# Optimization experiments

Hardware: AMD Instinct MI355X
Metric: run time of the kernel (lower is better)

The kernel has to match this reference:

```python
"""One layer of a bidirectional hybrid encoder trunk (macaron + parallel gated token mixers).

Inputs:
  x          (BATCH, SEQ, D_MODEL) float32 residual stream
  positions  (BATCH, SEQ) int32 absolute token positions (rotary phase)
  parameters stacked with a leading DEPTH axis (final_norm is (D_MODEL,)).
Output:
  (BATCH, SEQ, D_MODEL) float32

Per layer:
  h = h + 1/2 * SwiGLU(RMSNorm(h))                          # macaron half-step FFN (pre)
  n = RMSNorm(h); z = n @ W_in                               # one combined input projection
     z -> [c_q | c_kv | k_rope | u_ssm | gate_attn | gate_ssm]
  attn = MLA(c_q, c_kv, k_rope)  (bidirectional, rotary on decoupled dims)
  ssm  = GLU(GELU(S5_fwd(u) + S5_bwd(u) + D*u))               # bidirectional complex-diagonal SSM
  h = h + (sig(gate_attn)*attn@W_oa + sig(gate_ssm)*ssm@W_os) @ W_out
  h = h + 1/2 * SwiGLU(RMSNorm(h))                          # macaron half-step FFN (post)
out = RMSNorm(h)
"""
import math
import jax, jax.numpy as jnp
from jax import lax

D_MODEL = 1024
BATCH = 8
SEQ = 8192
DEPTH = 1

MLA_HEADS = 8
Q_LORA_RANK = 256
KV_LORA_RANK = 128
QK_NOPE_DIM = 64
QK_ROPE_DIM = 32
V_HEAD_DIM = 64
ROPE_THETA = 10000.0
Q_BLOCK = 128
SSM_GROUP = 16
SSM_GROUPS = 32
SSM_WIDTH = SSM_GROUP * SSM_GROUPS
SSM_STATE = 64
DT_MIN = 0.001
DT_MAX = 0.1
D_FF = 2816
FFN_RES = 0.5
EPS = 1e-6
MAX_POS_OFFSET = 4096

OFF_CQ = 0
OFF_CKV = OFF_CQ + Q_LORA_RANK
OFF_KR = OFF_CKV + KV_LORA_RANK
OFF_U = OFF_KR + QK_ROPE_DIM
OFF_GA = OFF_U + SSM_WIDTH
OFF_GS = OFF_GA + D_MODEL
IN_PROJ = OFF_GS + D_MODEL


def _rmsnorm(x, g):
    x32 = x.astype(jnp.float32)
    y = x32 * lax.rsqrt(jnp.mean(x32 * x32, axis=-1, keepdims=True) + EPS)
    return (y * g.astype(jnp.float32)).astype(x.dtype)


def _swiglu(x, w_gate, w_up, w_down):
    return (jax.nn.silu(x @ w_gate) * (x @ w_up)) @ w_down


def _rope_tables(positions):
    inv_freq = ROPE_THETA ** (-jnp.arange(0, QK_ROPE_DIM, 2, dtype=jnp.float32) / QK_ROPE_DIM)
    ang = positions.astype(jnp.float32)[..., None] * inv_freq
    return jnp.cos(ang), jnp.sin(ang)


def _apply_rope(t, cos, sin):
    half = t.shape[-1] // 2
    cos = cos.astype(t.dtype)
    sin = sin.astype(t.dtype)
    t1, t2 = t[..., :half], t[..., half:]
    return jnp.concatenate([t1 * cos - t2 * sin, t2 * cos + t1 * sin], axis=-1)


def _mla_attention(q_nope, q_rope, k_nope, k_rope, v):
    """Bidirectional MLA attention swept over 128-query blocks.
    q_nope (B,S,H,dn), q_rope (B,S,H,dr), k_nope (B,S,H,dn), k_rope (B,S,dr) shared, v (B,S,H,dv)."""
    b, s, h, _ = q_nope.shape
    dv = v.shape[-1]
    n_blk = s // Q_BLOCK
    scale = (QK_NOPE_DIM + QK_ROPE_DIM) ** -0.5

    def blocks(t):
        return t.reshape((b, n_blk, Q_BLOCK) + t.shape[2:]).swapaxes(0, 1)

    def attend(qs):
        qn, qr = qs
        sc = (jnp.einsum('bqhd,bkhd->bhqk', qn, k_nope)
              + jnp.einsum('bqhr,bkr->bhqk', qr, k_rope))
        p = jax.nn.softmax(sc.astype(jnp.float32) * scale, axis=-1).astype(v.dtype)
        return jnp.einsum('bhqk,bkhd->bqhd', p, v)

    o = lax.map(attend, (blocks(q_nope), blocks(q_rope)))
    return o.swapaxes(0, 1).reshape(b, s, h * dv)


def _ssm_direction(u, lam_re, lam_im, log_dt, b_re, b_im, c_re, c_im, reverse):
    """One direction of the grouped S5 layer, float32.
    u (S,B,G,I) real; lam (G,P); log_dt (G,); b (G,P,I); c (G,I,P). Returns Re(C h) (S,B,G,I)."""
    dt = jnp.exp(log_dt)[:, None]
    mag = jnp.exp(lam_re * dt)
    lb_re = mag * jnp.cos(lam_im * dt)
    lb_im = mag * jnp.sin(lam_im * dt)
    den = lam_re * lam_re + lam_im * lam_im
    nr = lb_re - 1.0
    k_re = (nr * lam_re + lb_im * lam_im) / den
    k_im = (lb_im * lam_re - nr * lam_im) / den
    bb_re = k_re[..., None] * b_re - k_im[..., None] * b_im
    bb_im = k_re[..., None] * b_im + k_im[..., None] * b_re
    x_re = jnp.einsum('sbgi,gpi->sbgp', u, bb_re)
    x_im = jnp.einsum('sbgi,gpi->sbgp', u, bb_im)
    seq = u.shape[0]
    a_re = jnp.broadcast_to(lb_re, (seq, 1) + lb_re.shape)
    a_im = jnp.broadcast_to(lb_im, (seq, 1) + lb_im.shape)

    def combine(e1, e2):
        ar1, ai1, xr1, xi1 = e1
        ar2, ai2, xr2, xi2 = e2
        ar = ar2 * ar1 - ai2 * ai1
        ai = ar2 * ai1 + ai2 * ar1
        xr = ar2 * xr1 - ai2 * xi1 + xr2
        xi = ar2 * xi1 + ai2 * xr1 + xi2
        return (ar, ai, xr, xi)

    _, _, h_re, h_im = lax.associative_scan(combine, (a_re, a_im, x_re, x_im),
                                            reverse=reverse, axis=0)
    return (jnp.einsum('sbgp,gip->sbgi', h_re, c_re)
            - jnp.einsum('sbgp,gip->sbgi', h_im, c_im))


def setup_inputs(seed: int = 0) -> dict:
    key = jax.random.key(seed)
    ks = iter(jax.random.split(key, 48))
    f32 = jnp.float32

    def nrm(shape, fan_in):
        return jax.random.normal(next(ks), shape, f32) * (fan_in ** -0.5)

    def gain(shape):
        return 1.0 + 0.02 * jax.random.normal(next(ks), shape, f32)

    L, D, G, P, I = DEPTH, D_MODEL, SSM_GROUPS, SSM_STATE, SSM_GROUP
    x = jax.random.normal(next(ks), (BATCH, SEQ, D), f32)
    offset = jax.random.randint(next(ks), (BATCH, 1), 0, MAX_POS_OFFSET, dtype=jnp.int32)
    positions = (jnp.arange(SEQ, dtype=jnp.int32)[None, :] + offset).astype(jnp.int32)

    n_idx = jnp.arange(P, dtype=f32)
    lam_re = -0.5 + 0.01 * jax.random.normal(next(ks), (L, 2, G, P), f32)
    lam_im = jnp.pi * n_idx + 0.01 * jax.random.normal(next(ks), (L, 2, G, P), f32)
    log_dt = jax.random.uniform(next(ks), (L, 2, G), f32,
                                minval=math.log(DT_MIN), maxval=math.log(DT_MAX))

    return {
        "x": x,
        "positions": positions,
        "ffn1_norm": gain((L, D)),
        "ffn1_w_gate": nrm((L, D, D_FF), D),
        "ffn1_w_up": nrm((L, D, D_FF), D),
        "ffn1_w_down": nrm((L, D_FF, D), D_FF),
        "mix_norm": gain((L, D)),
        "w_in": nrm((L, D, IN_PROJ), D),
        "q_norm": gain((L, Q_LORA_RANK)),
        "w_uq": nrm((L, Q_LORA_RANK, MLA_HEADS * (QK_NOPE_DIM + QK_ROPE_DIM)), Q_LORA_RANK),
        "kv_norm": gain((L, KV_LORA_RANK)),
        "w_ukv": nrm((L, KV_LORA_RANK, MLA_HEADS * (QK_NOPE_DIM + V_HEAD_DIM)), KV_LORA_RANK),
        "w_o_attn": nrm((L, MLA_HEADS * V_HEAD_DIM, D), MLA_HEADS * V_HEAD_DIM),
        "ssm_lambda_re": lam_re,
        "ssm_lambda_im": lam_im,
        "ssm_log_dt": log_dt,
        "ssm_b_re": nrm((L, 2, G, P, I), 2 * I),
        "ssm_b_im": nrm((L, 2, G, P, I), 2 * I),
        "ssm_c_re": nrm((L, 2, G, I, P), 2 * P),
        "ssm_c_im": nrm((L, 2, G, I, P), 2 * P),
        "ssm_d": jax.random.normal(next(ks), (L, SSM_WIDTH), f32),
        "w_glu": nrm((L, SSM_WIDTH, 2 * SSM_WIDTH), SSM_WIDTH),
        "b_glu": 0.01 * jax.random.normal(next(ks), (L, 2 * SSM_WIDTH), f32),
        "w_o_ssm": nrm((L, SSM_WIDTH, D), SSM_WIDTH),
        "w_out": nrm((L, D, D), D),
        "ffn2_norm": gain((L, D)),
        "ffn2_w_gate": nrm((L, D, D_FF), D),
        "ffn2_w_up": nrm((L, D, D_FF), D),
        "ffn2_w_down": nrm((L, D_FF, D), D_FF),
        "final_norm": gain((D,)),
    }


def reference(x, positions, ffn1_norm, ffn1_w_gate, ffn1_w_up, ffn1_w_down, mix_norm, w_in,
              q_norm, w_uq, kv_norm, w_ukv, w_o_attn, ssm_lambda_re, ssm_lambda_im,
              ssm_log_dt, ssm_b_re, ssm_b_im, ssm_c_re, ssm_c_im, ssm_d, w_glu, b_glu,
              w_o_ssm, w_out, ffn2_norm, ffn2_w_gate, ffn2_w_up, ffn2_w_down, final_norm):
    b, s, _ = x.shape
    f32 = jnp.float32
    cos, sin = _rope_tables(positions)
    h = x
    for l in range(DEPTH):
        h = h + FFN_RES * _swiglu(_rmsnorm(h, ffn1_norm[l]), ffn1_w_gate[l], ffn1_w_up[l], ffn1_w_down[l])

        n = _rmsnorm(h, mix_norm[l])
        z = n @ w_in[l]
        c_q = z[..., OFF_CQ:OFF_CKV]
        c_kv = z[..., OFF_CKV:OFF_KR]
        k_r = z[..., OFF_KR:OFF_U]
        u = z[..., OFF_U:OFF_GA]
        g_attn = z[..., OFF_GA:OFF_GS]
        g_ssm = z[..., OFF_GS:IN_PROJ]

        q = (_rmsnorm(c_q, q_norm[l]) @ w_uq[l]).reshape(b, s, MLA_HEADS, QK_NOPE_DIM + QK_ROPE_DIM)
        q_nope = q[..., :QK_NOPE_DIM]
        q_rope = _apply_rope(q[..., QK_NOPE_DIM:], cos[:, :, None, :], sin[:, :, None, :])
        kv = (_rmsnorm(c_kv, kv_norm[l]) @ w_ukv[l]).reshape(b, s, MLA_HEADS, QK_NOPE_DIM + V_HEAD_DIM)
        k_nope = kv[..., :QK_NOPE_DIM]
        v = kv[..., QK_NOPE_DIM:]
        k_rope = _apply_rope(k_r, cos, sin)
        attn = _mla_attention(q_nope, q_rope, k_nope, k_rope, v)

        u32 = u.astype(f32)
        ug = u32.reshape(b, s, SSM_GROUPS, SSM_GROUP).swapaxes(0, 1)
        y_dirs = []
        for direction, rev in ((0, False), (1, True)):
            y_dirs.append(_ssm_direction(
                ug,
                ssm_lambda_re[l, direction].astype(f32), ssm_lambda_im[l, direction].astype(f32),
                ssm_log_dt[l, direction].astype(f32),
                ssm_b_re[l, direction].astype(f32), ssm_b_im[l, direction].astype(f32),
                ssm_c_re[l, direction].astype(f32), ssm_c_im[l, direction].astype(f32),
                rev))
        y_ssm = (y_dirs[0] + y_dirs[1]).swapaxes(0, 1).reshape(b, s, SSM_WIDTH)
        y_ssm = (y_ssm + ssm_d[l].astype(f32) * u32).astype(x.dtype)
        glu = jax.nn.gelu(y_ssm) @ w_glu[l] + b_glu[l]
        ssm_out = glu[..., :SSM_WIDTH] * jax.nn.sigmoid(glu[..., SSM_WIDTH:])

        merged = (jax.nn.sigmoid(g_attn) * (attn @ w_o_attn[l])
                  + jax.nn.sigmoid(g_ssm) * (ssm_out @ w_o_ssm[l]))
        h = h + merged @ w_out[l]

        h = h + FFN_RES * _swiglu(_rmsnorm(h, ffn2_norm[l]), ffn2_w_gate[l], ffn2_w_up[l], ffn2_w_down[l])
    return _rmsnorm(h, final_norm)
```

## Files before the change

kernel.hip:

```cpp
#include <hip/hip_runtime.h>
#include <hip/hip_cooperative_groups.h>
#include <cstdio>
#include <cstdint>
namespace cg = cooperative_groups;

#define LAS __attribute__((address_space(3)))
#define DI __device__ __forceinline__
typedef unsigned short bf16_t;
typedef short bf16x8 __attribute__((ext_vector_type(8)));
typedef short s16x4 __attribute__((ext_vector_type(4)));
typedef float f32x2 __attribute__((ext_vector_type(2)));
typedef float f32x4 __attribute__((ext_vector_type(4)));
typedef float f32x16 __attribute__((ext_vector_type(16)));
typedef unsigned u32x2 __attribute__((ext_vector_type(2)));
typedef unsigned u32x4 __attribute__((ext_vector_type(4)));
typedef __bf16 bf16x2_t __attribute__((ext_vector_type(2)));

constexpr int NB = 8, SEQ = 8192, T = NB * SEQ, D = 1024, FF = 2816, NH = 8;
constexpr int NIN = 3072;
constexpr int CL = 32, NCH = SEQ / CL;
constexpr int MG = T / CL;
constexpr int KP = 768;
constexpr float EPS = 1e-6f;
constexpr float QSCALE = 0.14724438f;

constexpr size_t MiB = 1u << 20, QM = MiB / 4;
constexpr size_t O_WGU1 = 0, O_WD1 = 11 * MiB, O_WGU2 = O_WD1 + 22 * QM, O_WD2 = O_WGU2 + 11 * MiB, O_WIN = O_WD2 + 22 * QM;
constexpr size_t O_WUQ = O_WIN + 6 * MiB, O_WUK = O_WUQ + 2 * QM, O_WUV = O_WUK + QM, O_WOA = O_WUV + QM, O_WGLU = O_WOA + MiB, O_WOS = O_WGLU + MiB, O_WOUT = O_WOS + MiB;
constexpr size_t O_WST = O_WOUT + 2 * MiB, O_WSS2 = O_WST + 8 * MiB, O_KT = O_WSS2 + 24 * MiB, O_AL = O_KT + 2 * MiB, O_SSQ = O_AL + QM;
constexpr size_t O_ROPE = O_SSQ + 6 * QM, O_HB = O_ROPE + 8 * MiB, O_H = O_HB + 128 * MiB, O_ACT = O_H + 256 * MiB, O_R4 = O_ACT + 352 * MiB;
constexpr size_t O_CQ = O_ACT, O_CKV = O_CQ + 32 * MiB, O_KR = O_CKV + 16 * MiB, O_APACK = O_KR + 4 * MiB, O_Q = O_APACK + 96 * MiB, O_KN = O_Q + 96 * MiB;
constexpr size_t O_MG = O_Q, O_MRG = O_HB;
constexpr size_t O_VT = O_R4, O_SLOC = O_VT + 64 * MiB, O_ATTN = O_SLOC + 64 * MiB, O_END = O_ATTN + 64 * MiB, O_GY = O_VT, O_SO = O_SLOC;
static_assert(O_KN + 64 * MiB <= O_R4, "act overlay");
static_assert(O_END <= 1024 * MiB, "workspace");
static_assert(O_WIN == 33 * MiB && O_ROPE % 256 == 0 && O_HB % 256 == 0, "map");

DI unsigned pk2(float lo, float hi) { f32x2 v = {lo, hi}; bf16x2_t b = __builtin_convertvector(v, bf16x2_t); return __builtin_bit_cast(unsigned, b); }
DI float bflo(unsigned u) { return __builtin_bit_cast(float, u << 16); }
DI float bfhi(unsigned u) { return __builtin_bit_cast(float, u & 0xffff0000u); }
DI float sigm(float x) { return __builtin_amdgcn_rcpf(1.0f + __expf(-x)); }
DI float silu(float x) { return x * sigm(x); }
DI float gelu_tanh(float x) { const float z = 1.5957691216f * (x + 0.044715f * x * x * x); return x * sigm(z); }
DI float wave_sum(float v) {
#pragma unroll
    for (int o = 1; o < 64; o <<= 1) v += __shfl_xor(v, o);
    return v;
}
DI int lane_id() { int l; asm volatile("v_mbcnt_lo_u32_b32 %0, -1, 0\n\tv_mbcnt_hi_u32_b32 %0, -1, %0" : "=v"(l)); return l; }
DI float max3f(float a, float b, float c) { return __builtin_fmaxf(__builtin_fmaxf(a, b), c); }
DI u32x4 pack8(f32x4 a, f32x4 b) { u32x4 w; w.x = pk2(a[0], a[1]); w.y = pk2(a[2], a[3]); w.z = pk2(b[0], b[1]); w.w = pk2(b[2], b[3]); return w; }

namespace pg8 {
constexpr int BM = 256, BK = 64, HALF = 128, HTB = HALF * BK * 2, STAGE_BYTES = 8 * HTB, NXCD = 8, WGM = 8;
DI int lds_byte(int r, int c) { const int st = (r >> 4) * 2 + (c >> 5), rr = r & 15, cc = c & 31, ob = rr * 64 + cc * 2; return st * 1024 + (ob ^ (((ob >> 9) & 1) << 5)); }
DI void stage_rc(int b, int& R, int& C) { const int st = b / 1024, sb = b % 1024, swz = sb ^ (((sb >> 9) & 1) << 5); R = (st >> 1) * 16 + swz / 64; C = (st & 1) * 32 + (swz % 64) / 2; }
DI int perm32(int rho) { const int n = rho >> 4, i = rho & 15; return 8 * (i >> 2) + 4 * n + (i & 3); }

// ... 271 lines not shown
#pragma unroll 8
    for (int i = 0; i < 32; ++i) { const int kk = 2 * i + (lane >> 5); scr[kk * 33 + (lane & 31)] = f(k0 + kk, n0 + (lane & 31)); }
    asm volatile("s_waitcnt lgkmcnt(0)" ::: "memory");
    const int c = lane & 7;
#pragma unroll
    for (int j = 0; j < 4; ++j) { const int n = (lane >> 3) + 8 * j; const LAS float* s = scr + (8 * c) * 33 + n;
        u32x4 o; o.x = pk2(s[0 * 33], s[1 * 33]); o.y = pk2(s[2 * 33], s[3 * 33]); o.z = pk2(s[4 * 33], s[5 * 33]); o.w = pk2(s[6 * 33], s[7 * 33]);
        *(u32x4*)(WT + (size_t)(n0 + n) * K + k0 + 8 * c) = o; }
    asm volatile("s_waitcnt lgkmcnt(0)" ::: "memory");
}
struct FGateUp { const float *wg, *wu, *gain; DI float operator()(int k, int n) const { const int col = (n >> 8) * 128 + (n & 127); const long delta = (n & 128) ? ((const char*)wu - (const char*)wg) : 0l; const float* w = (const float*)((const char*)wg + delta); return w[(size_t)k * FF + col] * gain[k]; } };
struct FPlain { const float* w; int N; DI float operator()(int k, int n) const { return w[(size_t)k * N + n]; } };
struct FWin { const float *w, *gain; DI float operator()(int k, int n) const {
    int src;
    if (n < 384) src = n; else if (n < 416) { const int j = n - 384; src = 384 + (j & 1) * 16 + (j >> 1); } else if (n < 512) src = -1; else src = n - 96;
    return src < 0 ? 0.f : w[(size_t)k * 2976 + src] * gain[k]; } };
struct FWuq { const float *w, *gain; DI float operator()(int k, int n) const { const int h = n / 96, d = n % 96; int src = n; if (d >= 64) { const int j = d - 64; src = h * 96 + 64 + (j & 1) * 16 + (j >> 1); } return w[(size_t)k * 768 + src] * gain[k]; } };
struct FWukv { const float *w, *gain; int off; DI float operator()(int k, int n) const { return w[(size_t)k * 1024 + (n >> 6) * 128 + off + (n & 63)] * gain[k]; } };
struct FWglu { const float* w; DI float operator()(int k, int n) const { return w[(size_t)k * 1024 + ((n >> 7) & 1) * 512 + (n >> 8) * 128 + (n & 127)]; } };

DI void lam_pow(float lre, float lim, float dt, float e, float& pr, float& pi) { const float mag = expf(e * lre * dt), ang = e * (lim * dt); pr = mag * cosf(ang); pi = mag * sinf(ang); }
DI void lam_kfac(float lre, float lim, float dt, float& kr, float& ki) { float br, bi; lam_pow(lre, lim, dt, 1.0f, br, bi); const float den = lre * lre + lim * lim, nr = br - 1.0f; kr = (nr * lre + bi * lim) / den; ki = (bi * lre - nr * lim) / den; }

constexpr int KS_STRIDE = 208, VS_STRIDE = 144, KS_BYTES = 64 * KS_STRIDE, VS_BYTES = 64 * VS_STRIDE, ABUF = KS_BYTES + VS_BYTES;
DI void attn_phase(LAS unsigned char* lds, const int wid, const bf16_t* Q, const bf16_t* Kn, const bf16_t* Kr, const bf16_t* Vt, bf16_t* O, int G, int c) {
    const int lane = lane_id(), tid = wid * 64 + lane, r = lane & 31, hh = lane >> 5;
    for (int it = 0;; ++it) {
        const long L = (long)it * G + c; if (L >= 2048) break;
        const int xcd = (int)(L & 7), idx = (int)(L >> 3), bh = (idx >> 5) * 8 + xcd, qb = idx & 31, b = bh >> 3, h = bh & 7;
        const size_t tok0 = (size_t)b * SEQ;
        const int q0 = qb * 256 + wid * 32;
        bf16x8 qf[6];
        { const bf16_t* qp = Q + (tok0 + q0 + r) * 768 + h * 96 + 8 * hh;
#pragma unroll
          for (int s = 0; s < 6; ++s) qf[s] = *(const bf16x8*)(qp + 16 * s); }
        f32x16 o0, o1, negm;
#pragma unroll
        for (int i = 0; i < 16; ++i) { o0[i] = 0.f; o1[i] = 0.f; negm[i] = 0.f; }
        float lrun = 0.f;
        const int skey = tid >> 3, sch = tid & 7;
        const int rkey = (tid & 255) >> 2, rch = tid & 3;
        const bf16_t* gkn = Kn + (tok0 + skey) * 512 + h * 64 + sch * 8;
        const bf16_t* gkr = Kr + (tok0 + rkey) * 32 + rch * 8;
        const bf16_t* gvt = Vt + (size_t)(h * 64 + skey) * T + tok0 + sch * 8;
        const unsigned lkn = skey * KS_STRIDE + sch * 16, lkr = rkey * KS_STRIDE + 128 + rch * 16, lvt = KS_BYTES + skey * VS_STRIDE + sch * 16;
        u32x4 rkn = *(const u32x4*)gkn, rvt = *(const u32x4*)gvt, rkr = {0u, 0u, 0u, 0u};
        if (tid < 256) rkr = *(const u32x4*)gkr;
        *(LAS u32x4*)(lds + lkn) = rkn; *(LAS u32x4*)(lds + lvt) = rvt; if (tid < 256) *(LAS u32x4*)(lds + lkr) = rkr;
        __syncthreads();
        for (int kt = 0; kt < SEQ / 64; ++kt) {
            const int cb = (kt & 1) * ABUF, nb = ((kt + 1) & 1) * ABUF;
            if (kt + 1 < SEQ / 64) { const size_t k1 = (size_t)(kt + 1) * 64;
                rkn = *(const u32x4*)(gkn + k1 * 512); rvt = *(const u32x4*)(gvt + k1); if (tid < 256) rkr = *(const u32x4*)(gkr + k1 * 32); }
            f32x16 s0 = negm, s1 = negm;
            const LAS unsigned char* kp = lds + cb + r * KS_STRIDE + hh * 16;
#pragma unroll
            for (int s = 0; s < 6; ++s) {
                const bf16x8 k0 = *(const LAS bf16x8*)(kp + s * 32), k1 = *(const LAS bf16x8*)(kp + 32 * KS_STRIDE + s * 32);
                s0 = __builtin_amdgcn_mfma_f32_32x32x16_bf16(k0, qf[s], s0, 0, 0, 0);
                s1 = __builtin_amdgcn_mfma_f32_32x32x16_bf16(k1, qf[s], s1, 0, 0, 0); }
            float mx = max3f(s0[0], s0[1], s0[2]);
#pragma unroll
            for (int i = 3; i < 15; i += 2) mx = max3f(mx, s0[i], s0[i + 1]);
            mx = max3f(mx, s0[15], s1[0]);
#pragma unroll
            for (int i = 1; i < 15; i += 2) mx = max3f(mx, s1[i], s1[i + 1]);
            mx = fmaxf(mx, s1[15]);
            mx = fmaxf(mx, __shfl_xor(mx, 32));
            const bool up = (kt == 0) | (mx > 6.0f);
            if (__builtin_amdgcn_ballot_w64(up) != 0ull) {
                const float delta = up ? mx : 0.f, alpha = __builtin_amdgcn_exp2f(-delta);
                lrun *= alpha;
#pragma unroll
                for (int i = 0; i < 16; ++i) { negm[i] -= delta; s0[i] -= delta; s1[i] -= delta; o0[i] *= alpha; o1[i] *= alpha; }
            }
            float ps = 0.f;
#pragma unroll
            for (int i = 0; i < 16; ++i) { s0[i] = __builtin_amdgcn_exp2f(s0[i]); s1[i] = __builtin_amdgcn_exp2f(s1[i]); ps += s0[i] + s1[i]; }
            lrun += ps;
            const LAS unsigned char* vp = lds + cb + KS_BYTES + r * VS_STRIDE + hh * 8;
#pragma unroll
            for (int s2 = 0; s2 < 4; ++s2) {
                u32x4 pw;
                if (s2 < 2) { const int e = 8 * (s2 & 1); pw.x = pk2(s0[e], s0[e + 1]); pw.y = pk2(s0[e + 2], s0[e + 3]); pw.z = pk2(s0[e + 4], s0[e + 5]); pw.w = pk2(s0[e + 6], s0[e + 7]); }
                else { const int e = 8 * (s2 & 1); pw.x = pk2(s1[e], s1[e + 1]); pw.y = pk2(s1[e + 2], s1[e + 3]); pw.z = pk2(s1[e + 4], s1[e + 5]); pw.w = pk2(s1[e + 6], s1[e + 7]); }
                const bf16x8 pf = __builtin_bit_cast(bf16x8, pw);
                const int ko = (32 * (s2 >> 1) + 16 * (s2 & 1)) * 2;
                u32x4 va, vb;
                { const u32x2 a0 = *(const LAS u32x2*)(vp + ko), a1 = *(const LAS u32x2*)(vp + ko + 16); va.x = a0.x; va.y = a0.y; va.z = a1.x; va.w = a1.y; }
                { const u32x2 a0 = *(const LAS u32x2*)(vp + 32 * VS_STRIDE + ko), a1 = *(const LAS u32x2*)(vp + 32 * VS_STRIDE + ko + 16); vb.x = a0.x; vb.y = a0.y; vb.z = a1.x; vb.w = a1.y; }
                o0 = __builtin_amdgcn_mfma_f32_32x32x16_bf16(__builtin_bit_cast(bf16x8, va), pf, o0, 0, 0, 0);
                o1 = __builtin_amdgcn_mfma_f32_32x32x16_bf16(__builtin_bit_cast(bf16x8, vb), pf, o1, 0, 0, 0); }
            if (kt + 1 < SEQ / 64) { *(LAS u32x4*)(lds + nb + lkn) = rkn; *(LAS u32x4*)(lds + nb + lvt) = rvt; if (tid < 256) *(LAS u32x4*)(lds + nb + lkr) = rkr; }
            __syncthreads();
        }
        lrun += __shfl_xor(lrun, 32);
        const float inv = 1.0f / lrun;
        bf16_t* op = O + (tok0 + q0 + r) * 512 + h * 64 + 4 * hh;
#pragma unroll
        for (int gq = 0; gq < 4; ++gq) {
            u32x2 w0, w1;
            w0.x = pk2(o0[4 * gq] * inv, o0[4 * gq + 1] * inv); w0.y = pk2(o0[4 * gq + 2] * inv, o0[4 * gq + 3] * inv);
            w1.x = pk2(o1[4 * gq] * inv, o1[4 * gq + 1] * inv); w1.y = pk2(o1[4 * gq + 2] * inv, o1[4 * gq + 3] * inv);
            *(u32x2*)(op + 8 * gq) = w0; *(u32x2*)(op + 32 + 8 * gq) = w1; }
    }
}


constexpr int LDS_BYTES = 147456;
#define WSB(off) ((bf16_t*)(KWS + (off)))
#define WSF(off) ((float*)(KWS + (off)))
#define SSQ(k) (WSF(O_SSQ) + (size_t)(k) * T)
__global__ void __launch_bounds__(512, 2) fwd_megakernel(Args args_unused) {
    extern __shared__ __attribute__((aligned(16))) unsigned char lds_raw[];
    LAS unsigned char* lds = (LAS unsigned char*)lds_raw;
    cg::grid_group grid = cg::this_grid();
    const int wid_s = __builtin_amdgcn_readfirstlane((int)threadIdx.x >> 6);
#define TID (wid_s * 64 + lane_id())
#define LANE (lane_id())
#define WID (wid_s)
#define GG ((int)gridDim.x)
#define CC ((int)blockIdx.x)
#define GW (CC * 8 + WID)
#define NGW (GG * 8)
#define GT ((long)CC * 512 + TID)
#define NGT ((long)GG * 512)

    {
        { float* z = SSQ(1); for (long i = GT; i < 5L * T; i += NGT) z[i] = 0.f; }
        { const float* x = INF(I_X); bf16_t* hb = WSB(O_HB); float* ssq1 = SSQ(0); const int lane = LANE;
          for (int row = GW; row < T; row += NGW) {
            const f32x4* xr = (const f32x4*)(x + (size_t)row * D) + lane; f32x4 v[4]; float s = 0.f;
#pragma unroll
            for (int j = 0; j < 4; ++j) { v[j] = xr[64 * j]; s += (v[j][0] * v[j][0] + v[j][1] * v[j][1]) + (v[j][2] * v[j][2] + v[j][3] * v[j][3]); }
            s = wave_sum(s); if (lane == 0) ssq1[row] = s;
            u32x2* o8 = (u32x2*)(hb + (size_t)row * D) + lane;
#pragma unroll
            for (int j = 0; j < 4; ++j) { u32x2 w; w.x = pk2(v[j][0], v[j][1]); w.y = pk2(v[j][2], v[j][3]); o8[64 * j] = w; }
          } }
        { const int* pos = (const int*)karg(I_POS); f32x2* rope = (f32x2*)(KWS + O_ROPE);
// ... 74 lines not shown
    grid.sync();

    { const float* kt = WSF(O_KT); const float* dsk = INF(I_DSK); bf16_t* wss2 = WSB(O_WSS2);
      for (long it = GT; it < 524288; it += NGT) {
        const int j = (int)it & 31, n = ((int)it >> 5) & 511, g = (int)it >> 14, tau = n >> 4, i = n & 15;
        f32x4 v[4];
#pragma unroll
        for (int q = 0; q < 4; ++q) v[q] = (f32x4){0.f, 0.f, 0.f, 0.f};
        if (j <= tau) { const f32x4* s = (const f32x4*)(kt + ((size_t)(g * 2 + 0) * 32 + (tau - j)) * 256 + i * 16);
#pragma unroll
            for (int q = 0; q < 4; ++q) v[q] += s[q]; }
        if (j >= tau) { const f32x4* s = (const f32x4*)(kt + ((size_t)(g * 2 + 1) * 32 + (j - tau)) * 256 + i * 16);
#pragma unroll
            for (int q = 0; q < 4; ++q) v[q] += s[q]; }
        if (j == tau) { const float dv = dsk[g * 16 + i];
#pragma unroll
            for (int q = 0; q < 4; ++q)
#pragma unroll
                for (int e = 0; e < 4; ++e) if (4 * q + e == i) v[q][e] += dv; }
        u32x4* o = (u32x4*)(wss2 + ((size_t)g * 512 + n) * KP + j * 16);
        o[0] = pack8(v[0], v[1]); o[1] = pack8(v[2], v[3]);
      } }
    { pg8::Gemm g{WSB(O_HB), WSB(O_WGU1), D, D, D, 0, 0}; pg8::Order S; S.init(T / 256, 22, 1, GG, CC); EpiSwiglu E{SSQ(0), WSB(O_ACT)}; pg8::gemm_phase(lds, wid_s, g, S, E); }
    grid.sync();
    { pg8::Gemm g{WSB(O_ACT), WSB(O_WD1), FF, FF, FF, 0, 0}; pg8::Order S; S.init(T / 256, 4, 1, GG, CC); EpiResid E{INF(I_X), WSF(O_H), 0.5f, WSB(O_HB), SSQ(1)}; pg8::gemm_phase(lds, wid_s, g, S, E); }
    grid.sync();
    { pg8::Gemm g{WSB(O_HB), WSB(O_WIN), D, D, D, 0, 0}; pg8::Order S; S.init(T / 256, 12, 1, GG, CC); EpiWin E{SSQ(0), (const f32x2*)(KWS + O_ROPE), KWS, (bf16_t*)KOUT}; pg8::gemm_phase(lds, wid_s, g, S, E); }
    grid.sync();
    { pg8::Gemm g{WSB(O_CQ), WSB(O_WUQ), 256, 256, 256, 0, 0}; pg8::Order S; S.init(T / 256, 3, 1, GG, CC); EpiQ E{SSQ(2), (const f32x2*)(KWS + O_ROPE), WSB(O_Q)}; pg8::gemm_phase(lds, wid_s, g, S, E); }
    { pg8::Gemm g{WSB(O_CKV), WSB(O_WUK), 128, 128, 128, 0, 0}; pg8::Order S; S.init(T / 256, 2, 1, GG, CC); EpiRowScale E{SSQ(3), 1.0f / 128, WSB(O_KN), 512}; pg8::gemm_phase(lds, wid_s, g, S, E); }
    { pg8::Gemm g{WSB(O_WUV), WSB(O_CKV), 128, 128, 128, 0, 0}; pg8::Order S; S.init(2, T / 256, 1, GG, CC); EpiVt E{SSQ(3), WSB(O_VT)}; pg8::gemm_phase(lds, wid_s, g, S, E); }
    { pg8::Gemm g{WSB(O_APACK), WSB(O_WST), KP, 512, 512, (size_t)MG * KP, (size_t)256 * 512}; pg8::Order S; S.init(MG / 256, 1, 32, GG, CC); EpiSloc E{WSF(O_SLOC)}; pg8::gemm_phase(lds, wid_s, g, S, E); }
    grid.sync();
    { const float* al = WSF(O_AL); const float* sloc = WSF(O_SLOC); bf16_t* apack = WSB(O_APACK); const int G = GG;
      for (int it = WID * G + CC; it < 512; it += 8 * G) {
        const int dir = it & 1, g = (it >> 1) & 31, b = it >> 6, p = LANE;
        const float ar = al[((g * 2 + dir) * 64 + p) * 2], ai_ = al[((g * 2 + dir) * 64 + p) * 2 + 1];
        float hr = 0.f, hi = 0.f;
        for (int c0 = 0; c0 < NCH; c0 += 8) {
            f32x2 s[8];
#pragma unroll
            for (int e = 0; e < 8; ++e) { const int cc = dir ? NCH - 1 - (c0 + e) : c0 + e; s[e] = *(const f32x2*)(sloc + ((size_t)g * MG + b * NCH + cc) * 256 + dir * 128 + 2 * p); }
#pragma unroll
            for (int e = 0; e < 8; ++e) { const int cc = dir ? NCH - 1 - (c0 + e) : c0 + e;
                *(unsigned*)(apack + ((size_t)g * MG + b * NCH + cc) * KP + 512 + dir * 128 + 2 * p) = pk2(hr, hi);
                const float nr = ar * hr - ai_ * hi + s[e][0], ni = ar * hi + ai_ * hr + s[e][1]; hr = nr; hi = ni; }
        }
      } }
    attn_phase(lds, wid_s, WSB(O_Q), WSB(O_KN), WSB(O_KR), WSB(O_VT), WSB(O_ATTN), GG, CC);
    grid.sync();
    { pg8::Gemm g{WSB(O_APACK), WSB(O_WSS2), KP, KP, KP, (size_t)MG * KP, (size_t)512 * KP}; pg8::Order S; S.init(MG / 256, 2, 32, GG, CC); EpiSsmOut E{WSB(O_GY)}; pg8::gemm_phase(lds, wid_s, g, S, E); }
    { pg8::Gemm g{WSB(O_ATTN), WSB(O_WOA), 512, 512, 512, 0, 0}; pg8::Order S; S.init(T / 256, 4, 1, GG, CC); EpiGate<0> E{(const bf16_t*)KOUT, nullptr, WSB(O_MRG)}; pg8::gemm_phase(lds, wid_s, g, S, E); }
    grid.sync();
    { pg8::Gemm g{WSB(O_GY), WSB(O_WGLU), 512, 512, 512, 0, 0}; pg8::Order S; S.init(T / 256, 4, 1, GG, CC); EpiGlu E{INF(I_BGLU), WSB(O_SO)}; pg8::gemm_phase(lds, wid_s, g, S, E); }
    grid.sync();
    { pg8::Gemm g{WSB(O_SO), WSB(O_WOS), 512, 512, 512, 0, 0}; pg8::Order S; S.init(T / 256, 4, 1, GG, CC); EpiGate<1> E{(const bf16_t*)KOUT + (size_t)T * D, WSB(O_MRG), WSB(O_MG)}; pg8::gemm_phase(lds, wid_s, g, S, E); }
    grid.sync();
    { pg8::Gemm g{WSB(O_MG), WSB(O_WOUT), D, D, D, 0, 0}; pg8::Order S; S.init(T / 256, 4, 1, GG, CC); EpiResid E{WSF(O_H), WSF(O_H), 1.0f, WSB(O_HB), SSQ(4)}; pg8::gemm_phase(lds, wid_s, g, S, E); }
    grid.sync();
    { pg8::Gemm g{WSB(O_HB), WSB(O_WGU2), D, D, D, 0, 0}; pg8::Order S; S.init(T / 256, 22, 1, GG, CC); EpiSwiglu E{SSQ(4), WSB(O_ACT)}; pg8::gemm_phase(lds, wid_s, g, S, E); }
    grid.sync();
    { pg8::Gemm g{WSB(O_ACT), WSB(O_WD2), FF, FF, FF, 0, 0}; pg8::Order S; S.init(T / 256, 4, 1, GG, CC); EpiResid E{WSF(O_H), KOUT, 0.5f, nullptr, SSQ(5)}; pg8::gemm_phase(lds, wid_s, g, S, E); }
    grid.sync();
    { const float* ssq4 = SSQ(5); float* out = KOUT; const f32x4* gn = (const f32x4*)INF(I_NF) + LANE; const int lane = LANE;
      for (int row = GW; row < T; row += NGW) {
        const float r = rstd_of(ssq4[row], 1.0f / D);
        f32x4* o = (f32x4*)(out + (size_t)row * D) + lane;
#pragma unroll
        for (int j = 0; j < 4; ++j) o[64 * j] = o[64 * j] * r * gn[64 * j];
      } }
}

extern "C" void kernel_launch(void* const* d_in, const int* in_sizes, int n_in, void* d_out, int out_size, void* d_ws, size_t ws_size, hipStream_t stream) {
    static int grid = 0;
    if (grid == 0) {
        if (n_in != 30 || out_size != T * D || ws_size < O_END) { fprintf(stderr, "kernel_launch: unexpected problem (n_in %d, out %d, ws %zu)\n", n_in, out_size, ws_size); grid = -1; return; }
        int dev = 0, cus = 0, per_cu = 0;
        (void)hipGetDevice(&dev); (void)hipDeviceGetAttribute(&cus, hipDeviceAttributeMultiprocessorCount, dev);
        if (hipFuncSetAttribute((const void*)fwd_megakernel, hipFuncAttributeMaxDynamicSharedMemorySize, LDS_BYTES) != hipSuccess) { fprintf(stderr, "kernel_launch: hipFuncSetAttribute failed\n"); grid = -1; return; }
        if (hipOccupancyMaxActiveBlocksPerMultiprocessor(&per_cu, (const void*)fwd_megakernel, 512, LDS_BYTES) != hipSuccess || per_cu < 1) { fprintf(stderr, "kernel_launch: occupancy query gave %d\n", per_cu); per_cu = 1; }
        (void)hipGetLastError();
        grid = cus * per_cu; if (grid > 256) grid = 256; grid &= ~7; if (grid < 8) grid = 8;
    }
    if (grid < 0) return;
    Args a{};
    for (int i = 0; i < 30; ++i) a.in[i] = d_in[i];
    a.out = (float*)d_out; a.ws = (unsigned char*)d_ws;
    void* kargs[] = {&a};
    hipError_t e = hipLaunchCooperativeKernel((const void*)fwd_megakernel, dim3(grid), dim3(512), kargs, LDS_BYTES, stream);
    if (e != hipSuccess) fprintf(stderr, "cooperative launch failed: %s (grid %d)\n", hipGetErrorString(e), grid);
}
```

Measured before the change: 5.652 ms.

## Software-pipeline attention QK/PV across key tiles and replace grid.sync with XCD barrier

The attention inner loop is restructured so the QK^T MFMAs for the next key tile run while softmax and PV for the current tile proceed, with K prefetched three tiles ahead and V two ahead, using separate K and V double buffers and a changed V LDS layout. Separately, every cooperative grid.sync is replaced by a custom two-level hierarchical barrier: per-XCD counters first, then a top-level counter, built on agent-scope atomics in a zeroed workspace control region with spin timeouts. The goal is to hide LDS and MFMA latency in attention and to make the many grid-wide barriers cheaper. The cost is higher register pressure, an extra memset before each launch, and a risk of incorrect results if a spin timeout fires.

```diff
diff --git a/kernel.hip b/kernel.hip
--- a/kernel.hip
+++ b/kernel.hip
@@ -33,7 +33,8 @@
 constexpr size_t O_MG = O_Q, O_MRG = O_HB;
 constexpr size_t O_VT = O_R4, O_SLOC = O_VT + 64 * MiB, O_ATTN = O_SLOC + 64 * MiB, O_END = O_ATTN + 64 * MiB, O_GY = O_VT, O_SO = O_SLOC;
 static_assert(O_KN + 64 * MiB <= O_R4, "act overlay");
-static_assert(O_END <= 1024 * MiB, "workspace");
+constexpr size_t O_CTL = O_END, CTL_BYTES = 16384, WS_NEED = O_CTL + CTL_BYTES;
+static_assert(WS_NEED <= 1024 * MiB, "workspace");
 static_assert(O_WIN == 33 * MiB && O_ROPE % 256 == 0 && O_HB % 256 == 0, "map");
 
 DI unsigned pk2(float lo, float hi) { f32x2 v = {lo, hi}; bf16x2_t b = __builtin_convertvector(v, bf16x2_t); return __builtin_bit_cast(unsigned, b); }
@@ -351,7 +352,56 @@
 DI void lam_pow(float lre, float lim, float dt, float e, float& pr, float& pi) { const float mag = expf(e * lre * dt), ang = e * (lim * dt); pr = mag * cosf(ang); pi = mag * sinf(ang); }
 DI void lam_kfac(float lre, float lim, float dt, float& kr, float& ki) { float br, bi; lam_pow(lre, lim, dt, 1.0f, br, bi); const float den = lre * lre + lim * lim, nr = br - 1.0f; kr = (nr * lre + bi * lim) / den; ki = (bi * lre - nr * lim) / den; }
 
-constexpr int KS_STRIDE = 208, VS_STRIDE = 144, KS_BYTES = 64 * KS_STRIDE, VS_BYTES = 64 * VS_STRIDE, ABUF = KS_BYTES + VS_BYTES;
+constexpr int KS_STRIDE = 208, VS_STRIDE = 144, KS_BYTES = 64 * KS_STRIDE, VS_BYTES = 64 * VS_STRIDE, VOFF = 2 * KS_BYTES, NKT = SEQ / 64;
+#define ATT_STEP(KTX, LKN, LKR, LVT, WKN, WKR, WVT, sc0, sc1, sn0, sn1) do { const int kt_ = (KTX); \
+            if ((kt_) + 3 < NKT) { const size_t k3 = (size_t)((kt_) + 3) * 64; LKN = *(const u32x4*)(gkn + k3 * 512); if (tid < 256) LKR = *(const u32x4*)(gkr + k3 * 32); } \
+            if ((kt_) + 2 < NKT) LVT = *(const u32x4*)(gvt + (size_t)((kt_) + 2) * 64); \
+            bf16x8 kf[12]; \
+            { const LAS unsigned char* kp = lds + ((kt_ + 1) & 1) * KS_BYTES + r * KS_STRIDE + hh * 16; \
+            _Pragma("unroll") \
+              for (int s = 0; s < 6; ++s) { kf[2 * s] = *(const LAS bf16x8*)(kp + s * 32); kf[2 * s + 1] = *(const LAS bf16x8*)(kp + 32 * KS_STRIDE + s * 32); } } \
+            __builtin_amdgcn_sched_barrier(0); \
+            float mx = max3f(sc0[0], sc0[1], sc0[2]); \
+            _Pragma("unroll") \
+            for (int i = 3; i < 15; i += 2) mx = max3f(mx, sc0[i], sc0[i + 1]); \
+            mx = max3f(mx, sc0[15], sc1[0]); \
+            _Pragma("unroll") \
+            for (int i = 1; i < 15; i += 2) mx = max3f(mx, sc1[i], sc1[i + 1]); \
+            mx = fmaxf(mx, sc1[15]); \
+            mx = fmaxf(mx, __shfl_xor(mx, 32)); \
+            const bool up = (kt_ == 0) | (mx > 6.0f); \
+            if (__builtin_amdgcn_ballot_w64(up) != 0ull) { \
+                const float delta = up ? mx : 0.f, alpha = __builtin_amdgcn_exp2f(-delta); \
+                lrun *= alpha; \
+            _Pragma("unroll") \
+                for (int i = 0; i < 16; ++i) { negm[i] -= delta; sc0[i] -= delta; sc1[i] -= delta; o0[i] *= alpha; o1[i] *= alpha; } \
+            } \
+            sn0 = negm; sn1 = negm; \
+            const LAS unsigned char* vp = lds + VOFF + (kt_ & 1) * VS_BYTES + r * VS_STRIDE + hh * 16; \
+            u32x4 vf[8]; \
+            _Pragma("unroll") \
+            for (int s2 = 0; s2 < 4; ++s2) { vf[2 * s2] = *(const LAS u32x4*)(vp + 32 * s2); vf[2 * s2 + 1] = *(const LAS u32x4*)(vp + 32 * VS_STRIDE + 32 * s2); } \
+            _Pragma("unroll") \
+            for (int s = 0; s < 6; ++s) { \
+                sn0 = __builtin_amdgcn_mfma_f32_32x32x16_bf16(kf[2 * s], qf[s], sn0, 0, 0, 0); \
+                sn1 = __builtin_amdgcn_mfma_f32_32x32x16_bf16(kf[2 * s + 1], qf[s], sn1, 0, 0, 0); } \
+            \
+            float ps = 0.f; \
+            _Pragma("unroll") \
+            for (int i = 0; i < 16; ++i) { sc0[i] = __builtin_amdgcn_exp2f(sc0[i]); sc1[i] = __builtin_amdgcn_exp2f(sc1[i]); ps += sc0[i] + sc1[i]; } \
+            lrun += ps; \
+            _Pragma("unroll") \
+            for (int s2 = 0; s2 < 4; ++s2) { \
+                u32x4 pw; \
+                if (s2 < 2) { const int e = 8 * (s2 & 1); pw.x = pk2(sc0[e], sc0[e + 1]); pw.y = pk2(sc0[e + 2], sc0[e + 3]); pw.z = pk2(sc0[e + 4], sc0[e + 5]); pw.w = pk2(sc0[e + 6], sc0[e + 7]); } \
+                else { const int e = 8 * (s2 & 1); pw.x = pk2(sc1[e], sc1[e + 1]); pw.y = pk2(sc1[e + 2], sc1[e + 3]); pw.z = pk2(sc1[e + 4], sc1[e + 5]); pw.w = pk2(sc1[e + 6], sc1[e + 7]); } \
+                const bf16x8 pf = __builtin_bit_cast(bf16x8, pw); \
+                o0 = __builtin_amdgcn_mfma_f32_32x32x16_bf16(__builtin_bit_cast(bf16x8, vf[2 * s2]), pf, o0, 0, 0, 0); \
+                o1 = __builtin_amdgcn_mfma_f32_32x32x16_bf16(__builtin_bit_cast(bf16x8, vf[2 * s2 + 1]), pf, o1, 0, 0, 0); } \
+            if ((kt_) + 2 < NKT) { *(LAS u32x4*)(lds + ((kt_) & 1) * KS_BYTES + lkn) = WKN; if (tid < 256) *(LAS u32x4*)(lds + ((kt_) & 1) * KS_BYTES + lkr) = WKR; } \
+            if ((kt_) + 1 < NKT) { *(LAS u32x2*)(lds + (((kt_) + 1) & 1) * VS_BYTES + lvt) = (u32x2){WVT.x, WVT.y}; *(LAS u32x2*)(lds + (((kt_) + 1) & 1) * VS_BYTES + lvt + 16) = (u32x2){WVT.z, WVT.w}; } \
+            __syncthreads(); \
+            } while (0)
 DI void attn_phase(LAS unsigned char* lds, const int wid, const bf16_t* Q, const bf16_t* Kn, const bf16_t* Kr, const bf16_t* Vt, bf16_t* O, int G, int c) {
     const int lane = lane_id(), tid = wid * 64 + lane, r = lane & 31, hh = lane >> 5;
     for (int it = 0;; ++it) {
@@ -372,56 +422,26 @@
         const bf16_t* gkn = Kn + (tok0 + skey) * 512 + h * 64 + sch * 8;
         const bf16_t* gkr = Kr + (tok0 + rkey) * 32 + rch * 8;
         const bf16_t* gvt = Vt + (size_t)(h * 64 + skey) * T + tok0 + sch * 8;
-        const unsigned lkn = skey * KS_STRIDE + sch * 16, lkr = rkey * KS_STRIDE + 128 + rch * 16, lvt = KS_BYTES + skey * VS_STRIDE + sch * 16;
+        const unsigned lkn = skey * KS_STRIDE + sch * 16, lkr = rkey * KS_STRIDE + 128 + rch * 16, lvt = VOFF + skey * VS_STRIDE + (sch >> 1) * 32 + (sch & 1) * 8;
         u32x4 rkn = *(const u32x4*)gkn, rvt = *(const u32x4*)gvt, rkr = {0u, 0u, 0u, 0u};
         if (tid < 256) rkr = *(const u32x4*)gkr;
-        *(LAS u32x4*)(lds + lkn) = rkn; *(LAS u32x4*)(lds + lvt) = rvt; if (tid < 256) *(LAS u32x4*)(lds + lkr) = rkr;
+        *(LAS u32x4*)(lds + lkn) = rkn; *(LAS u32x2*)(lds + lvt) = (u32x2){rvt.x, rvt.y}; *(LAS u32x2*)(lds + lvt + 16) = (u32x2){rvt.z, rvt.w}; if (tid < 256) *(LAS u32x4*)(lds + lkr) = rkr;
+        rkn = *(const u32x4*)(gkn + 64 * 512); if (tid < 256) rkr = *(const u32x4*)(gkr + 64 * 32);
+        *(LAS u32x4*)(lds + KS_BYTES + lkn) = rkn; if (tid < 256) *(LAS u32x4*)(lds + KS_BYTES + lkr) = rkr;
         __syncthreads();
-        for (int kt = 0; kt < SEQ / 64; ++kt) {
-            const int cb = (kt & 1) * ABUF, nb = ((kt + 1) & 1) * ABUF;
-            if (kt + 1 < SEQ / 64) { const size_t k1 = (size_t)(kt + 1) * 64;
-                rkn = *(const u32x4*)(gkn + k1 * 512); rvt = *(const u32x4*)(gvt + k1); if (tid < 256) rkr = *(const u32x4*)(gkr + k1 * 32); }
-            f32x16 s0 = negm, s1 = negm;
-            const LAS unsigned char* kp = lds + cb + r * KS_STRIDE + hh * 16;
-#pragma unroll
-            for (int s = 0; s < 6; ++s) {
-                const bf16x8 k0 = *(const LAS bf16x8*)(kp + s * 32), k1 = *(const LAS bf16x8*)(kp + 32 * KS_STRIDE + s * 32);
-                s0 = __builtin_amdgcn_mfma_f32_32x32x16_bf16(k0, qf[s], s0, 0, 0, 0);
-                s1 = __builtin_amdgcn_mfma_f32_32x32x16_bf16(k1, qf[s], s1, 0, 0, 0); }
-            float mx = max3f(s0[0], s0[1], s0[2]);
-#pragma unroll
-            for (int i = 3; i < 15; i += 2) mx = max3f(mx, s0[i], s0[i + 1]);
-            mx = max3f(mx, s0[15], s1[0]);
-#pragma unroll
-            for (int i = 1; i < 15; i += 2) mx = max3f(mx, s1[i], s1[i + 1]);
-            mx = fmaxf(mx, s1[15]);
-            mx = fmaxf(mx, __shfl_xor(mx, 32));
-            const bool up = (kt == 0) | (mx > 6.0f);
-            if (__builtin_amdgcn_ballot_w64(up) != 0ull) {
-                const float delta = up ? mx : 0.f, alpha = __builtin_amdgcn_exp2f(-delta);
-                lrun *= alpha;
-#pragma unroll
-                for (int i = 0; i < 16; ++i) { negm[i] -= delta; s0[i] -= delta; s1[i] -= delta; o0[i] *= alpha; o1[i] *= alpha; }
-            }
-            float ps = 0.f;
-#pragma unroll
-            for (int i = 0; i < 16; ++i) { s0[i] = __builtin_amdgcn_exp2f(s0[i]); s1[i] = __builtin_amdgcn_exp2f(s1[i]); ps += s0[i] + s1[i]; }
-            lrun += ps;
-            const LAS unsigned char* vp = lds + cb + KS_BYTES + r * VS_STRIDE + hh * 8;
-#pragma unroll
-            for (int s2 = 0; s2 < 4; ++s2) {
-                u32x4 pw;
-                if (s2 < 2) { const int e = 8 * (s2 & 1); pw.x = pk2(s0[e], s0[e + 1]); pw.y = pk2(s0[e + 2], s0[e + 3]); pw.z = pk2(s0[e + 4], s0[e + 5]); pw.w = pk2(s0[e + 6], s0[e + 7]); }
-                else { const int e = 8 * (s2 & 1); pw.x = pk2(s1[e], s1[e + 1]); pw.y = pk2(s1[e + 2], s1[e + 3]); pw.z = pk2(s1[e + 4], s1[e + 5]); pw.w = pk2(s1[e + 6], s1[e + 7]); }
-                const bf16x8 pf = __builtin_bit_cast(bf16x8, pw);
-                const int ko = (32 * (s2 >> 1) + 16 * (s2 & 1)) * 2;
-                u32x4 va, vb;
-                { const u32x2 a0 = *(const LAS u32x2*)(vp + ko), a1 = *(const LAS u32x2*)(vp + ko + 16); va.x = a0.x; va.y = a0.y; va.z = a1.x; va.w = a1.y; }
-                { const u32x2 a0 = *(const LAS u32x2*)(vp + 32 * VS_STRIDE + ko), a1 = *(const LAS u32x2*)(vp + 32 * VS_STRIDE + ko + 16); vb.x = a0.x; vb.y = a0.y; vb.z = a1.x; vb.w = a1.y; }
-                o0 = __builtin_amdgcn_mfma_f32_32x32x16_bf16(__builtin_bit_cast(bf16x8, va), pf, o0, 0, 0, 0);
-                o1 = __builtin_amdgcn_mfma_f32_32x32x16_bf16(__builtin_bit_cast(bf16x8, vb), pf, o1, 0, 0, 0); }
-            if (kt + 1 < SEQ / 64) { *(LAS u32x4*)(lds + nb + lkn) = rkn; *(LAS u32x4*)(lds + nb + lvt) = rvt; if (tid < 256) *(LAS u32x4*)(lds + nb + lkr) = rkr; }
-            __syncthreads();
+        f32x16 sc0 = negm, sc1 = negm, sd0, sd1;
+        { const LAS unsigned char* kp = lds + r * KS_STRIDE + hh * 16;
+#pragma unroll
+          for (int s = 0; s < 6; ++s) {
+              const bf16x8 k0 = *(const LAS bf16x8*)(kp + s * 32), k1 = *(const LAS bf16x8*)(kp + 32 * KS_STRIDE + s * 32);
+              sc0 = __builtin_amdgcn_mfma_f32_32x32x16_bf16(k0, qf[s], sc0, 0, 0, 0);
+              sc1 = __builtin_amdgcn_mfma_f32_32x32x16_bf16(k1, qf[s], sc1, 0, 0, 0); } }
+        __syncthreads();
+        u32x4 akn = *(const u32x4*)(gkn + (size_t)2 * 64 * 512), avt = *(const u32x4*)(gvt + 64), akr = {0u, 0u, 0u, 0u}, bkn, bkr = {0u, 0u, 0u, 0u}, bvt;
+        if (tid < 256) akr = *(const u32x4*)(gkr + (size_t)2 * 64 * 32);
+        for (int kt = 0; kt < NKT; kt += 2) {
+            ATT_STEP(kt, bkn, bkr, bvt, akn, akr, avt, sc0, sc1, sd0, sd1);
+            ATT_STEP(kt + 1, akn, akr, avt, bkn, bkr, bvt, sd0, sd1, sc0, sc1);
         }
         lrun += __shfl_xor(lrun, 32);
         const float inv = 1.0f / lrun;
@@ -435,6 +455,73 @@
     }
 }
 
+#define XB_TMO      128
+#define XB_XCNT(j)  (256  + 64 * (j))
+#define XB_XSUB(j)  (1280 + 64 * (j))
+#define XB_XGEN(j)  (2304 + 64 * (j))
+#define XB_TOP      3328
+#define XB_TOPGEN   3392
+#define XCD_BAR_WORDS 3456
+#define XB_SPIN_CAP (1u << 18)
+
+__device__ __forceinline__ unsigned xb_ld(unsigned* p)              { return __hip_atomic_load(p, __ATOMIC_RELAXED, __HIP_MEMORY_SCOPE_AGENT); }
+__device__ __forceinline__ unsigned xb_add(unsigned* p, unsigned v) { return __hip_atomic_fetch_add(p, v, __ATOMIC_RELAXED, __HIP_MEMORY_SCOPE_AGENT); }
+__device__ __forceinline__ unsigned xb_xcc_id() { return (unsigned)__builtin_amdgcn_s_getreg((3 << 11) | 20) & 0xFu; }
+#define XB_SPIN(cond, bar) do { unsigned _sp = 0; while (cond) { __builtin_amdgcn_s_sleep(1); \
+    if ((++_sp & 255u) == 0u) { if (xb_ld(&(bar)[XB_TMO])) break; if (_sp > XB_SPIN_CAP) { atomicAdd(&(bar)[XB_TMO], 1u); break; } } } } while (0)
+
+struct XcdBarrier {
+    unsigned* bar; unsigned x;
+    volatile LAS unsigned* st;
+};
+
+__device__ __forceinline__ XcdBarrier xcd_barrier_post(unsigned* bar, volatile LAS unsigned* st, const bool t0) {
+    XcdBarrier b; b.bar = bar; b.x = xb_xcc_id(); b.st = st;
+    if (t0) (void)xb_add(&bar[XB_XCNT(b.x)], 1u);
+    return b;
+}
+__device__ __forceinline__ void xcd_barrier_complete(unsigned* bar, unsigned x, unsigned& nloc, unsigned& nx) {
+    const unsigned G = gridDim.x * gridDim.y * gridDim.z;
+    unsigned sum, cnt, mine, sp = 0u;
+    for (;;) {
+        sum = 0u; cnt = 0u; mine = 0u;
+#pragma unroll
+        for (unsigned j = 0; j < 16; ++j) { const unsigned c = xb_ld(&bar[XB_XCNT(j)]); sum += c; cnt += (c > 0u) ? 1u : 0u; mine = (j == x) ? c : mine; }
+        if (sum == G) break;
+        __builtin_amdgcn_s_sleep(1);
+        if ((++sp & 255u) == 0u) { if (xb_ld(&bar[XB_TMO])) break; if (sp > XB_SPIN_CAP) { atomicAdd(&bar[XB_TMO], 1u); break; } }
+    }
+    nloc = mine > 0u ? mine : 1u; nx = cnt > 0u ? cnt : 1u;
+}
+
+__device__ __forceinline__ void xcd_barrier(const XcdBarrier& b, const bool t0) {
+    asm volatile("s_waitcnt vmcnt(0)" ::: "memory");
+    __syncthreads();
+    if (t0) {
+        unsigned* bar = b.bar;
+        __builtin_amdgcn_s_waitcnt(0);
+        unsigned nloc = b.st[0], nx = b.st[1];
+        if (nloc == 0u) { xcd_barrier_complete(bar, b.x, nloc, nx); b.st[0] = nloc; b.st[1] = nx; }
+        const unsigned old = xb_add(&bar[XB_XSUB(b.x)], 1u);
+        const unsigned gen = old / nloc;
+        if (old + 1u == (gen + 1u) * nloc) {
+            __builtin_amdgcn_fence(__ATOMIC_RELEASE, "agent");
+            asm volatile("s_waitcnt vmcnt(0)" ::: "memory");
+            const unsigned og = xb_add(&bar[XB_TOP], 1u);
+            const unsigned tg = og / nx;
+            if (og + 1u == (tg + 1u) * nx) xb_add(&bar[XB_TOPGEN], 1u);
+            else XB_SPIN(xb_ld(&bar[XB_TOPGEN]) == tg, bar);
+            __builtin_amdgcn_fence(__ATOMIC_ACQUIRE, "agent");
+            xb_add(&bar[XB_XGEN(b.x)], 1u);
+            asm volatile("s_waitcnt vmcnt(0)" ::: "memory");
+        } else {
+            XB_SPIN(xb_ld(&bar[XB_XGEN(b.x)]) == gen, bar);
+            __builtin_amdgcn_fence(__ATOMIC_ACQUIRE, "agent");
+            asm volatile("s_waitcnt vmcnt(0)" ::: "memory");
+        }
+    }
+    __syncthreads();
+}
 
 constexpr int LDS_BYTES = 147456;
 #define WSB(off) ((bf16_t*)(KWS + (off)))
@@ -445,6 +532,12 @@
     LAS unsigned char* lds = (LAS unsigned char*)lds_raw;
     cg::grid_group grid = cg::this_grid();
     const int wid_s = __builtin_amdgcn_readfirstlane((int)threadIdx.x >> 6);
+#define BAR_ST ((volatile LAS unsigned*)(lds + 131072 + 64))
+#define T0 (wid_s == 0 && lane_id() == 0)
+    if (T0) { BAR_ST[0] = 0u; BAR_ST[1] = 0u; }
+    __syncthreads();
+    (void)xcd_barrier_post((unsigned*)(KWS + O_CTL), BAR_ST, T0);
+#define GRID_BAR() do { XcdBarrier b_; b_.bar = (unsigned*)(KWS + O_CTL); b_.x = xb_xcc_id(); b_.st = BAR_ST; xcd_barrier(b_, T0); } while (0)
 #define TID (wid_s * 64 + lane_id())
 #define LANE (lane_id())
 #define WID (wid_s)
@@ -565,16 +658,16 @@
         o[0] = pack8(v[0], v[1]); o[1] = pack8(v[2], v[3]);
       } }
     { pg8::Gemm g{WSB(O_HB), WSB(O_WGU1), D, D, D, 0, 0}; pg8::Order S; S.init(T / 256, 22, 1, GG, CC); EpiSwiglu E{SSQ(0), WSB(O_ACT)}; pg8::gemm_phase(lds, wid_s, g, S, E); }
-    grid.sync();
+    GRID_BAR();
     { pg8::Gemm g{WSB(O_ACT), WSB(O_WD1), FF, FF, FF, 0, 0}; pg8::Order S; S.init(T / 256, 4, 1, GG, CC); EpiResid E{INF(I_X), WSF(O_H), 0.5f, WSB(O_HB), SSQ(1)}; pg8::gemm_phase(lds, wid_s, g, S, E); }
-    grid.sync();
+    GRID_BAR();
     { pg8::Gemm g{WSB(O_HB), WSB(O_WIN), D, D, D, 0, 0}; pg8::Order S; S.init(T / 256, 12, 1, GG, CC); EpiWin E{SSQ(0), (const f32x2*)(KWS + O_ROPE), KWS, (bf16_t*)KOUT}; pg8::gemm_phase(lds, wid_s, g, S, E); }
-    grid.sync();
+    GRID_BAR();
     { pg8::Gemm g{WSB(O_CQ), WSB(O_WUQ), 256, 256, 256, 0, 0}; pg8::Order S; S.init(T / 256, 3, 1, GG, CC); EpiQ E{SSQ(2), (const f32x2*)(KWS + O_ROPE), WSB(O_Q)}; pg8::gemm_phase(lds, wid_s, g, S, E); }
     { pg8::Gemm g{WSB(O_CKV), WSB(O_WUK), 128, 128, 128, 0, 0}; pg8::Order S; S.init(T / 256, 2, 1, GG, CC); EpiRowScale E{SSQ(3), 1.0f / 128, WSB(O_KN), 512}; pg8::gemm_phase(lds, wid_s, g, S, E); }
     { pg8::Gemm g{WSB(O_WUV), WSB(O_CKV), 128, 128, 128, 0, 0}; pg8::Order S; S.init(2, T / 256, 1, GG, CC); EpiVt E{SSQ(3), WSB(O_VT)}; pg8::gemm_phase(lds, wid_s, g, S, E); }
     { pg8::Gemm g{WSB(O_APACK), WSB(O_WST), KP, 512, 512, (size_t)MG * KP, (size_t)256 * 512}; pg8::Order S; S.init(MG / 256, 1, 32, GG, CC); EpiSloc E{WSF(O_SLOC)}; pg8::gemm_phase(lds, wid_s, g, S, E); }
-    grid.sync();
+    GRID_BAR();
     { const float* al = WSF(O_AL); const float* sloc = WSF(O_SLOC); bf16_t* apack = WSB(O_APACK); const int G = GG;
       for (int it = WID * G + CC; it < 512; it += 8 * G) {
         const int dir = it & 1, g = (it >> 1) & 31, b = it >> 6, p = LANE;
@@ -591,20 +684,20 @@
         }
       } }
     attn_phase(lds, wid_s, WSB(O_Q), WSB(O_KN), WSB(O_KR), WSB(O_VT), WSB(O_ATTN), GG, CC);
-    grid.sync();
+    GRID_BAR();
     { pg8::Gemm g{WSB(O_APACK), WSB(O_WSS2), KP, KP, KP, (size_t)MG * KP, (size_t)512 * KP}; pg8::Order S; S.init(MG / 256, 2, 32, GG, CC); EpiSsmOut E{WSB(O_GY)}; pg8::gemm_phase(lds, wid_s, g, S, E); }
     { pg8::Gemm g{WSB(O_ATTN), WSB(O_WOA), 512, 512, 512, 0, 0}; pg8::Order S; S.init(T / 256, 4, 1, GG, CC); EpiGate<0> E{(const bf16_t*)KOUT, nullptr, WSB(O_MRG)}; pg8::gemm_phase(lds, wid_s, g, S, E); }
-    grid.sync();
+    GRID_BAR();
     { pg8::Gemm g{WSB(O_GY), WSB(O_WGLU), 512, 512, 512, 0, 0}; pg8::Order S; S.init(T / 256, 4, 1, GG, CC); EpiGlu E{INF(I_BGLU), WSB(O_SO)}; pg8::gemm_phase(lds, wid_s, g, S, E); }
-    grid.sync();
+    GRID_BAR();
     { pg8::Gemm g{WSB(O_SO), WSB(O_WOS), 512, 512, 512, 0, 0}; pg8::Order S; S.init(T / 256, 4, 1, GG, CC); EpiGate<1> E{(const bf16_t*)KOUT + (size_t)T * D, WSB(O_MRG), WSB(O_MG)}; pg8::gemm_phase(lds, wid_s, g, S, E); }
-    grid.sync();
+    GRID_BAR();
     { pg8::Gemm g{WSB(O_MG), WSB(O_WOUT), D, D, D, 0, 0}; pg8::Order S; S.init(T / 256, 4, 1, GG, CC); EpiResid E{WSF(O_H), WSF(O_H), 1.0f, WSB(O_HB), SSQ(4)}; pg8::gemm_phase(lds, wid_s, g, S, E); }
-    grid.sync();
+    GRID_BAR();
     { pg8::Gemm g{WSB(O_HB), WSB(O_WGU2), D, D, D, 0, 0}; pg8::Order S; S.init(T / 256, 22, 1, GG, CC); EpiSwiglu E{SSQ(4), WSB(O_ACT)}; pg8::gemm_phase(lds, wid_s, g, S, E); }
-    grid.sync();
+    GRID_BAR();
     { pg8::Gemm g{WSB(O_ACT), WSB(O_WD2), FF, FF, FF, 0, 0}; pg8::Order S; S.init(T / 256, 4, 1, GG, CC); EpiResid E{WSF(O_H), KOUT, 0.5f, nullptr, SSQ(5)}; pg8::gemm_phase(lds, wid_s, g, S, E); }
-    grid.sync();
+    GRID_BAR();
     { const float* ssq4 = SSQ(5); float* out = KOUT; const f32x4* gn = (const f32x4*)INF(I_NF) + LANE; const int lane = LANE;
       for (int row = GW; row < T; row += NGW) {
         const float r = rstd_of(ssq4[row], 1.0f / D);
@@ -617,7 +710,7 @@
 extern "C" void kernel_launch(void* const* d_in, const int* in_sizes, int n_in, void* d_out, int out_size, void* d_ws, size_t ws_size, hipStream_t stream) {
     static int grid = 0;
     if (grid == 0) {
-        if (n_in != 30 || out_size != T * D || ws_size < O_END) { fprintf(stderr, "kernel_launch: unexpected problem (n_in %d, out %d, ws %zu)\n", n_in, out_size, ws_size); grid = -1; return; }
+        if (n_in != 30 || out_size != T * D || ws_size < WS_NEED) { fprintf(stderr, "kernel_launch: unexpected problem (n_in %d, out %d, ws %zu)\n", n_in, out_size, ws_size); grid = -1; return; }
         int dev = 0, cus = 0, per_cu = 0;
         (void)hipGetDevice(&dev); (void)hipDeviceGetAttribute(&cus, hipDeviceAttributeMultiprocessorCount, dev);
         if (hipFuncSetAttribute((const void*)fwd_megakernel, hipFuncAttributeMaxDynamicSharedMemorySize, LDS_BYTES) != hipSuccess) { fprintf(stderr, "kernel_launch: hipFuncSetAttribute failed\n"); grid = -1; return; }
@@ -626,6 +719,7 @@
         grid = cus * per_cu; if (grid > 256) grid = 256; grid &= ~7; if (grid < 8) grid = 8;
     }
     if (grid < 0) return;
+    if (hipMemsetAsync((char*)d_ws + O_CTL, 0, CTL_BYTES, stream) != hipSuccess) { fprintf(stderr, "kernel_launch: memset of the barrier words failed\n"); return; }
     Args a{};
     for (int i = 0; i < 30; ++i) a.in[i] = d_in[i];
     a.out = (float*)d_out; a.ws = (unsigned char*)d_ws;
```

Result: faster. 5.418 ms (-4.1%).
